# Kernel tuning notes

Hardware: AMD Instinct MI355X
Metric: run time of the kernel (lower is better)

Reference implementation:

```python
import jax, jax.numpy as jnp
from jax import lax
import numpy as np

D_MODEL = 1024
BATCH = 16
SEQ = 256
DEPTH = 4
DEC_BATCH = 4
DEC_SEQ = 1024
PAST_LEN = 256

GRID_W = 64
N_MIXERS = 3
N_MLA = (DEPTH + 2) // N_MIXERS
N_CONV = (DEPTH + 1) // N_MIXERS
N_SSD = DEPTH // N_MIXERS

MLA_HEADS = 16
QK_NOPE = 64
QK_ROPE = 32
QK_DIM = QK_NOPE + QK_ROPE
V_HEAD = 64
Q_LORA = 384
KV_LORA = 256
ROPE_AXIS = QK_ROPE // 2
ROPE_BASE = 10000.0
Q_BLOCK = 128

CONV_WIDTH = 31

SSD_INNER = 2 * D_MODEL
SSD_HEADDIM = 64
SSD_HEADS = SSD_INNER // SSD_HEADDIM
SSD_GROUPS = 4
SSD_STATE = 128
SSD_CONV = 5
SSD_CONV_DIM = SSD_INNER + 2 * SSD_GROUPS * SSD_STATE
SSD_IN_DIM = SSD_INNER + SSD_CONV_DIM + 2 * SSD_HEADS
CHUNK = 128

FFN_HIDDEN = ((8 * D_MODEL + 3 * 256 - 1) // (3 * 256)) * 256
EPS = 1e-6


def rmsnorm(x, g):
    x32 = x.astype(jnp.float32)
    y = x32 * lax.rsqrt(jnp.mean(x32 * x32, axis=-1, keepdims=True) + EPS)
    return (y * g.astype(jnp.float32)).astype(x.dtype)


def layernorm(x, g, b):
    x32 = x.astype(jnp.float32)
    xc = x32 - jnp.mean(x32, axis=-1, keepdims=True)
    y = xc * lax.rsqrt(jnp.mean(xc * xc, axis=-1, keepdims=True) + EPS)
    return (y * g.astype(jnp.float32) + b.astype(jnp.float32)).astype(x.dtype)


def adaln(cond, w, b):
    return jnp.split(jax.nn.silu(cond) @ w + b, 6, axis=-1)


def modulate(h, shift, scale):
    return h * (1 + scale) + shift


def swiglu(h, w_in, w_out):
    a, u = jnp.split(h @ w_in, 2, axis=-1)
    return (jax.nn.silu(a) * u) @ w_out


def axial_angles(n_tok):
    rows = n_tok // GRID_W
    row = jnp.repeat(jnp.arange(rows, dtype=jnp.float32), GRID_W)
    col = jnp.tile(jnp.arange(GRID_W, dtype=jnp.float32), rows)
    inv = ROPE_BASE ** (-jnp.arange(0, ROPE_AXIS, 2, dtype=jnp.float32) / ROPE_AXIS)
    return row[:, None] * inv, col[:, None] * inv


def rotate_half(x, ang):
    m = ang.shape[-1]
    cos = jnp.cos(ang)[:, None, :].astype(x.dtype)
    sin = jnp.sin(ang)[:, None, :].astype(x.dtype)
    x1, x2 = x[..., :m], x[..., m:]
    return jnp.concatenate([x1 * cos - x2 * sin, x2 * cos + x1 * sin], axis=-1)


def axial_rope(x, ang_r, ang_c):
    pe = x[..., QK_NOPE:]
    return jnp.concatenate([x[..., :QK_NOPE], rotate_half(pe[..., :ROPE_AXIS], ang_r),
                            rotate_half(pe[..., ROPE_AXIS:], ang_c)], axis=-1)


def attention(q, k, v):
    b, tq, h, dk = q.shape
    scale = dk ** -0.5
    qb = q.reshape(b, tq // Q_BLOCK, Q_BLOCK, h, dk).transpose(1, 0, 2, 3, 4)

    def block(qi):
        s = jnp.einsum('bqhd,bkhd->bhqk', qi, k).astype(jnp.float32) * scale
        p = jax.nn.softmax(s, axis=-1).astype(v.dtype)
        return jnp.einsum('bhqk,bkhd->bqhd', p, v)

    o = lax.map(block, qb)
    return o.transpose(1, 0, 2, 3, 4).reshape(b, tq, h, v.shape[-1])


def mla_queries(h, w_dq, g_q, w_uq, g_qn):
    b, t, _ = h.shape
    q = (rmsnorm(h @ w_dq, g_q) @ w_uq).reshape(b, t, MLA_HEADS, QK_DIM)
    return rmsnorm(q, g_qn)


def mla_kv_latent(h, w_dkv, g_kv):
    kv = h @ w_dkv
    return rmsnorm(kv[..., :KV_LORA], g_kv), kv[..., KV_LORA:]


def mla_keys_values(ckv, kpe, w_ukv, g_kn):
    b, s, _ = ckv.shape
    kv = (ckv @ w_ukv).reshape(b, s, MLA_HEADS, QK_NOPE + V_HEAD)
    k_pe = jnp.broadcast_to(kpe[:, :, None, :], (b, s, MLA_HEADS, QK_ROPE))
    k = jnp.concatenate([kv[..., :QK_NOPE], k_pe], axis=-1)
    return rmsnorm(k, g_kn), kv[..., QK_NOPE:]


def mla_output(q, k, v, w_o):
    b, t = q.shape[:2]
    return attention(q, k, v).reshape(b, t, MLA_HEADS * V_HEAD) @ w_o


def mla_context(h, w_dq, g_q, w_uq, w_dkv, g_kv, w_ukv, g_qn, g_kn, w_o):
    q = mla_queries(h, w_dq, g_q, w_uq, g_qn)
    ckv, kpe = mla_kv_latent(h, w_dkv, g_kv)
    k, v = mla_keys_values(ckv, kpe, w_ukv, g_kn)
    return mla_output(q, k, v, w_o), ckv, kpe


def mla_latent(h, ckv_ctx, kpe_ctx, ang_r, ang_c, w_dq, g_q, w_uq, w_dkv, g_kv, w_ukv, g_qn, g_kn, w_o):
    q = axial_rope(mla_queries(h, w_dq, g_q, w_uq, g_qn), ang_r, ang_c)
    ckv, kpe = mla_kv_latent(h, w_dkv, g_kv)
    k_l, v_l = mla_keys_values(ckv, kpe, w_ukv, g_kn)
    k_l = axial_rope(k_l, ang_r, ang_c)
    k_c, v_c = mla_keys_values(ckv_ctx, kpe_ctx, w_ukv, g_kn)
    k = jnp.concatenate([k_c, k_l], axis=1)
    v = jnp.concatenate([v_c, v_l], axis=1)
    return mla_output(q, k, v, w_o)


def depthwise_conv(x, w, b):
    pad = (w.shape[0] - 1) // 2
    y = lax.conv_general_dilated(x, w[:, None, :], window_strides=(1,), padding=[(pad, pad)],
                                 dimension_numbers=('NWC', 'WIO', 'NWC'),
                                 feature_group_count=x.shape[-1])
    return y + b


def conv_module(h, w_pw1, b_pw1, w_dw, b_dw, g_ln, b_ln, w_pw2, b_pw2):
    a, g = jnp.split(h @ w_pw1 + b_pw1, 2, axis=-1)
    u = a * jax.nn.sigmoid(g)
    u = jax.nn.silu(layernorm(depthwise_conv(u, w_dw, b_dw), g_ln, b_ln))
    return u @ w_pw2 + b_pw2


def ssd_scan(x, dt, a, bm, cm, d_skip, h0):
    f32 = jnp.float32
    b, L, H, P = x.shape
    G, N = bm.shape[-2:]
    R = H // G
    nc = L // CHUNK
    xr = x.astype(f32).reshape(b, nc, CHUNK, G, R, P)
    dtr = dt.reshape(b, nc, CHUNK, G, R)
    br = bm.astype(f32).reshape(b, nc, CHUNK, G, N)
    cr = cm.astype(f32).reshape(b, nc, CHUNK, G, N)
    a_cum = jnp.cumsum(dtr * a.reshape(G, R), axis=2)
    xdt = xr * dtr[..., None]
    ac = jnp.moveaxis(a_cum, 2, -1)
    seg = ac[..., :, None] - ac[..., None, :]
    lower = jnp.tril(jnp.ones((CHUNK, CHUNK), dtype=bool))
    lmat = jnp.exp(jnp.where(lower, seg, -jnp.inf))
    cb = jnp.einsum('bcign,bcjgn->bcgij', cr, br)
    y_diag = jnp.einsum('bcgrij,bcjgrp->bcigrp', cb[:, :, :, None] * lmat, xdt)
    decay_in = jnp.exp(a_cum[:, :, -1:] - a_cum)
    states = jnp.einsum('bcjgn,bcjgrp->bcgrpn', br, xdt * decay_in[..., None])
    chunk_decay = jnp.exp(a_cum[:, :, -1])

    def step(hc, inp):
        st, dec = inp
        return hc * dec[..., None, None] + st, hc

    h_fin, h_prev = lax.scan(step, h0.astype(f32).reshape(b, G, R, P, N),
                             (jnp.moveaxis(states, 1, 0), jnp.moveaxis(chunk_decay, 1, 0)))
    h_prev = jnp.moveaxis(h_prev, 0, 1)
    y_off = jnp.einsum('bcign,bcgrpn->bcigrp', cr, h_prev) * jnp.exp(a_cum)[..., None]
    y = y_diag + y_off + xr * d_skip.astype(f32).reshape(G, R)[..., None]
    return y.reshape(b, L, H, P).astype(x.dtype), h_fin.reshape(b, H, P, N).astype(x.dtype)


def ssd_mixer(h, h0, w_in, w_conv, b_conv, dt_bias, a_log, d_skip, g_norm, w_out):
    b, t, _ = h.shape
    zxbcdt = h @ w_in
    z = zxbcdt[..., :SSD_INNER]
    xbc = jax.nn.silu(depthwise_conv(zxbcdt[..., SSD_INNER:SSD_INNER + SSD_CONV_DIM], w_conv, b_conv))
    dt_raw = zxbcdt[..., SSD_INNER + SSD_CONV_DIM:].reshape(b, t, 2, SSD_HEADS).astype(jnp.float32)
    gn = SSD_GROUPS * SSD_STATE
    x = xbc[..., :SSD_INNER].reshape(b, t, SSD_HEADS, SSD_HEADDIM)
    bm = xbc[..., SSD_INNER:SSD_INNER + gn].reshape(b, t, SSD_GROUPS, SSD_STATE)
    cm = xbc[..., SSD_INNER + gn:].reshape(b, t, SSD_GROUPS, SSD_STATE)
    dt = jax.nn.softplus(dt_raw + dt_bias.astype(jnp.float32))
    a = -jnp.exp(a_log.astype(jnp.float32))
    flip = lambda u: jnp.flip(u, axis=1)
    y_f, s_f = ssd_scan(x, dt[:, :, 0], a[0], bm, cm, d_skip[0], h0[:, 0])
    y_b, s_b = ssd_scan(flip(x), flip(dt[:, :, 1]), a[1], flip(bm), flip(cm), d_skip[1], h0[:, 1])
    y = (y_f + flip(y_b)).reshape(b, t, SSD_INNER)
    yz = (y * jax.nn.silu(z)).reshape(b, t, SSD_GROUPS, SSD_INNER // SSD_GROUPS)
    y = rmsnorm(yz, g_norm.reshape(SSD_GROUPS, SSD_INNER // SSD_GROUPS)).reshape(b, t, SSD_INNER)
    return y @ w_out, jnp.stack([s_f, s_b], axis=1)


def setup_inputs(seed: int = 0) -> dict:
    key = jax.random.key(seed)
    ks = iter(jax.random.split(key, 48))
    f32 = jnp.float32
    D = D_MODEL

    def nrm(shape, scale=1.0):
        return jax.random.normal(next(ks), shape, f32) * scale

    def gain(shape):
        return 1.0 + nrm(shape, 0.05)

    dt0 = jnp.exp(jax.random.uniform(next(ks), (N_SSD, 2, SSD_HEADS), f32,
                                     minval=np.log(0.001), maxval=np.log(0.1)))
    return {
        'x_prompt': nrm((BATCH, SEQ, D)),
        'x_sample': nrm((DEC_BATCH, DEC_SEQ, D)),
        'cache_ckv': nrm((DEC_BATCH, N_MLA, PAST_LEN, KV_LORA)),
        'cache_kpe': nrm((DEC_BATCH, N_MLA, PAST_LEN, QK_ROPE)),
        'state_ssm': nrm((DEC_BATCH, N_SSD, 2, SSD_HEADS, SSD_HEADDIM, SSD_STATE), 0.1),
        'c': nrm((DEC_BATCH, D)),
        'c_ctx': nrm((D,)),
        'w_ada': nrm((DEPTH, D, 6 * D), 0.5 * D ** -0.5),
        'b_ada': nrm((DEPTH, 6 * D), 0.02),
        'g_norm1': gain((DEPTH, D)),
        'g_norm2': gain((DEPTH, D)),
        'mla_w_dq': nrm((N_MLA, D, Q_LORA), D ** -0.5),
        'mla_g_q': gain((N_MLA, Q_LORA)),
        'mla_w_uq': nrm((N_MLA, Q_LORA, MLA_HEADS * QK_DIM), Q_LORA ** -0.5),
        'mla_w_dkv': nrm((N_MLA, D, KV_LORA + QK_ROPE), D ** -0.5),
        'mla_g_kv': gain((N_MLA, KV_LORA)),
        'mla_w_ukv': nrm((N_MLA, KV_LORA, MLA_HEADS * (QK_NOPE + V_HEAD)), KV_LORA ** -0.5),
        'mla_g_qn': gain((N_MLA, QK_DIM)),
        'mla_g_kn': gain((N_MLA, QK_DIM)),
        'mla_w_o': nrm((N_MLA, MLA_HEADS * V_HEAD, D), (MLA_HEADS * V_HEAD) ** -0.5),
        'cv_w_pw1': nrm((N_CONV, D, 2 * D), D ** -0.5),
        'cv_b_pw1': nrm((N_CONV, 2 * D), 0.02),
        'cv_w_dw': nrm((N_CONV, CONV_WIDTH, D), CONV_WIDTH ** -0.5),
        'cv_b_dw': nrm((N_CONV, D), 0.02),
        'cv_g_ln': gain((N_CONV, D)),
# ... rest of the reference not shown
```

## Files before the change

### kernel.hip

```cpp
#include <hip/hip_runtime.h>
#include <cstdint>
#include <cstdio>

constexpr int DM = 1024, T = 8192, TP = 4096;
constexpr int NCTX = 1024;
constexpr int QL = 384, KVL = 256, ROPE = 32, NOPE = 64, QKD = 96, VH = 64, NH = 16;
constexpr int FFH = 2816;
constexpr int SSI = 2048, SSH = 32, SSP = 64, SSN = 128, SSG = 4, SSCD = 3072, SSIN = 5184;
constexpr float EPS = 1e-6f;
constexpr size_t OUT_YP = 0, OUT_CKV = 8388608, OUT_KPE = 10485760, OUT_SSM = 10747904;

__device__ __forceinline__ int cond_of_row(int r) { return r < TP ? 0 : 1 + ((r - TP) >> 10); }
__device__ __forceinline__ void row_pos(int r, int& t, int& L) { if (r < TP) { t = r & 255; L = 256; } else { t = (r - TP) & 1023; L = 1024; } }
__device__ __forceinline__ float softplus_f(float x) { return fmaxf(x, 0.f) + log1pf(expf(-fabsf(x))); }

__device__ __forceinline__ float rope_inv(int i) { return i == 0 ? 1.f : i == 1 ? 0.31622776601683794f : i == 2 ? 0.1f : i == 3 ? 0.031622776601683794f : i == 4 ? 0.01f : i == 5 ? 0.0031622776601683794f : i == 6 ? 0.001f : 0.00031622776601683794f; }

__device__ __forceinline__ int olane() { int l; asm volatile("v_mbcnt_lo_u32_b32 %0, -1, 0\n\tv_mbcnt_hi_u32_b32 %0, -1, %0" : "=v"(l)); return l; }
__device__ __forceinline__ int obid() { int b = blockIdx.x; asm volatile("" : "+s"(b)); return b; }
namespace pg8 {
#define PG8_LAS __attribute__((address_space(3)))
typedef unsigned short bf16_t;
typedef short bf16x8 __attribute__((ext_vector_type(8)));
typedef float f32x4 __attribute__((ext_vector_type(4)));
typedef unsigned u32x4 __attribute__((ext_vector_type(4)));
constexpr int BM = 256, BK = 64, HALF = 128, HTB = HALF * BK * 2  , STAGE_BYTES = 8 * HTB, NXCD = 8, WGM = 8;

__host__ __device__ __forceinline__ int lds_byte(int r, int c) { const int st = (r >> 4) * 2 + (c >> 5), rr = r & 15, cc = c & 31, ob = rr * 64 + cc * 2; return st * 1024 + (ob ^ (((ob >> 9) & 1) << 5)); }
__host__ __device__ __forceinline__ void stage_rc(int b, int& R, int& C) { const int st = b / 1024, sb = b % 1024, swz = sb ^ (((sb >> 9) & 1) << 5); R = (st >> 1) * 16 + swz / 64; C = (st & 1) * 32 + (swz % 64) / 2; }
__host__ __device__ __forceinline__ int perm32(int rho) { const int n = rho >> 4, i = rho & 15; return 8 * (i >> 2) + 4 * n + (i & 3); }

struct Unit { int pm, pn; };
struct Gemm { const bf16_t* A; const bf16_t* Bt; int M, N, K; };

struct StaticOrder {
    int nM, nN, nwg, G, c;
    __host__ __device__ void init(int M, int N, int G_, int c_) { nM = M / BM; nN = N / BM; nwg = nM * nN; G = G_; c = c_; }
    __host__ __device__ bool next(int i, Unit& u) const {
        const long L = (long)i * G + c; if (L >= nwg) return false;
        int wgid = (int)L; { const int q = nwg / NXCD, r = nwg % NXCD, xcd = wgid % NXCD, off = wgid / NXCD; wgid = (xcd < r ? xcd * (q + 1) : r * (q + 1) + (xcd - r) * q) + off; }
        const int nig = WGM * nN, gid = wgid / nig, fm = gid * WGM, gsz = (nM - fm) < WGM ? (nM - fm) : WGM;
        u.pm = fm + ((wgid % nig) % gsz); u.pn = (wgid % nig) / gsz; return true;
    }
    __device__ __forceinline__ void a_ready(const Unit&) const {}
    __device__ __forceinline__ void done(const Unit&) const {}
};
__device__ __forceinline__ unsigned cvt_pk_bf16(float lo, float hi) { unsigned r; asm volatile("v_cvt_pk_bf16_f32 %0, %1, %2" : "=v"(r) : "v"(lo), "v"(hi)); return r; }
typedef unsigned u32x2 __attribute__((ext_vector_type(2)));
#define PG8_GAS __attribute__((address_space(1)))
__device__ __forceinline__ void st16(void* p, u32x4 v) { *(PG8_GAS u32x4*)p = v; }
__device__ __forceinline__ void st16f(void* p, f32x4 v) { *(PG8_GAS f32x4*)p = v; }
__device__ __forceinline__ void st8(void* p, u32x2 v) { *(PG8_GAS u32x2*)p = v; }
__device__ __forceinline__ f32x4 ld16f(const float* p) { return *(const PG8_GAS f32x4*)p; }
__device__ __forceinline__ float ld4f(const float* p) { return *(const PG8_GAS float*)p; }
__device__ __forceinline__ float fast_sigmoid(float x) { return __builtin_amdgcn_rcpf(1.f + __builtin_amdgcn_exp2f(-1.4426950408889634f * x)); }

constexpr int SW_LD = 5632;
__device__ __forceinline__ int cond_of_pm(int pm) { return pm < 16 ? 0 : 1 + ((pm - 16) >> 2); }
__device__ __forceinline__ void stage_rstat_sw(const float* rstat, const float* sw, const Unit& u, int slot, int wid, int lane, PG8_LAS unsigned char* tabs) {
    PG8_LAS unsigned char* tab = tabs + slot * 2048;
    if (wid < 4) __builtin_amdgcn_global_load_lds((const unsigned*)(rstat + u.pm * BM + wid * 64 + lane), (PG8_LAS unsigned*)(tab + wid * 256), 4, 0, 0);
    else __builtin_amdgcn_global_load_lds((const unsigned*)(sw + (size_t)cond_of_pm(u.pm) * SW_LD + u.pn * BM + (wid - 4) * 64 + lane), (PG8_LAS unsigned*)(tab + 1024 + (wid - 4) * 256), 4, 0, 0);
}
template <int NBJ> struct EpiF32 {
    static constexpr bool PERM = false, AFTER_DRAIN = false, STAGE_IN = false;
    float* C; int ldc; const float* rstat; const float* sw;
    __device__ __forceinline__ void operator()(const f32x4 (&acc)[2][2][4][2], const Unit& u, int wr_, int wc_, int fr_, int fq_, const PG8_LAS unsigned char* tab) const {
        const int t_ = olane(), wr = wr_, wc = wc_, fr = t_ & 15, fq = t_ >> 4; (void)fr_; (void)fq_; (void)tab;
        const int row0 = u.pm * BM + wr * 64 + fr, col0 = u.pn * (HALF * NBJ) + wc * 32 + 4 * fq;
#pragma unroll
        for (int ai = 0; ai < 2; ++ai)
#pragma unroll
            for (int m = 0; m < 4; ++m) { float* rowp = C + (size_t)(row0 + ai * HALF + m * 16) * ldc + col0;
                const float rs = rstat ? __builtin_amdgcn_rsqf(ld4f(rstat + row0 + ai * HALF + m * 16) * (1.f / 1024) + 1e-6f) : 1.f; const float* swp = sw ? sw + (size_t)cond_of_pm(u.pm) * SW_LD + col0 : nullptr;
#pragma unroll
                for (int bj = 0; bj < NBJ; ++bj)
#pragma unroll
                    for (int n = 0; n < 2; ++n) { f32x4 v = acc[ai][bj][m][n] * rs; if (swp) v += ld16f(swp + bj * HALF + n * 16); st16f(rowp + bj * HALF + n * 16, v); } }
    }
};
struct EpiBf16P {
    static constexpr bool PERM = true, AFTER_DRAIN = false, STAGE_IN = false;
    bf16_t* O; int ldc;
    __device__ __forceinline__ void operator()(const f32x4 (&acc)[2][2][4][2], const Unit& u, int wr_, int wc_, int fr_, int fq_, const PG8_LAS unsigned char* tab) const {
        const int t_ = olane(), wr = wr_, wc = wc_, fr = t_ & 15, fq = t_ >> 4; (void)fr_; (void)fq_; (void)tab;
        const int row0 = u.pm * BM + wr * 64 + fr, col0 = u.pn * BM + wc * 32 + 8 * fq;
#pragma unroll
        for (int ai = 0; ai < 2; ++ai)
#pragma unroll
            for (int m = 0; m < 4; ++m) { bf16_t* rowp = O + (size_t)(row0 + ai * HALF + m * 16) * ldc + col0;
#pragma unroll
                for (int bj = 0; bj < 2; ++bj) { const f32x4 v0 = acc[ai][bj][m][0], v1 = acc[ai][bj][m][1]; u32x4 w;
                    w.x = cvt_pk_bf16(v0[0], v0[1]); w.y = cvt_pk_bf16(v0[2], v0[3]); w.z = cvt_pk_bf16(v1[0], v1[1]); w.w = cvt_pk_bf16(v1[2], v1[3]);
                    st16(rowp + bj * HALF, w); } }
    }
};
struct EpiSsdIn {
    static constexpr bool PERM = true, AFTER_DRAIN = false, STAGE_IN = true;
    bf16_t* Z; bf16_t* XP; float* DT; const float* rstat; const float* sw;
    __device__ __forceinline__ void stage_in(const Unit& u, int slot, int wid, int lane, PG8_LAS unsigned char* tabs) const { stage_rstat_sw(rstat, sw, u, slot, wid, lane, tabs); }
    __device__ __forceinline__ void operator()(const f32x4 (&acc)[2][2][4][2], const Unit& u, int wr_, int wc_, int fr_, int fq_, const PG8_LAS unsigned char* tab) const {
        const int t_ = olane(), wr = wr_, wc = wc_, fr = t_ & 15, fq = t_ >> 4; (void)fr_; (void)fq_;
        const int row0 = u.pm * BM + wr * 64 + fr;
        const PG8_LAS float* trs = (const PG8_LAS float*)tab + wr * 64 + fr; const PG8_LAS float* swp = (const PG8_LAS float*)(tab + 1024) + wc * 32 + 8 * fq;
        if (u.pn < 20) {
            bf16_t* base = u.pn < 8 ? Z : XP; const int ld = u.pn < 8 ? 2048 : 3072, colt = (u.pn < 8 ? u.pn : u.pn - 8) * BM, col0 = colt + wc * 32 + 8 * fq;
#pragma unroll
            for (int ai = 0; ai < 2; ++ai)
#pragma unroll
                for (int m = 0; m < 4; ++m) { bf16_t* rowp = base + (size_t)(row0 + ai * HALF + m * 16) * ld + col0;
                    const float rs = __builtin_amdgcn_rsqf(trs[ai * HALF + m * 16] * (1.f / 1024) + 1e-6f);
#pragma unroll
                    for (int bj = 0; bj < 2; ++bj) { const f32x4 v0 = acc[ai][bj][m][0] * rs + *(const PG8_LAS f32x4*)(swp + bj * HALF), v1 = acc[ai][bj][m][1] * rs + *(const PG8_LAS f32x4*)(swp + bj * HALF + 4); u32x4 w;
                        w.x = cvt_pk_bf16(v0[0], v0[1]); w.y = cvt_pk_bf16(v0[2], v0[3]); w.z = cvt_pk_bf16(v1[0], v1[1]); w.w = cvt_pk_bf16(v1[2], v1[3]);
                        st16(rowp + bj * HALF, w); } }
        } else if (wc < 2) {
#pragma unroll
            for (int ai = 0; ai < 2; ++ai)
#pragma unroll
                for (int m = 0; m < 4; ++m) { float* rp = DT + (size_t)(row0 + ai * HALF + m * 16) * 64 + wc * 32 + 8 * fq;
                    const float rs = __builtin_amdgcn_rsqf(trs[ai * HALF + m * 16] * (1.f / 1024) + 1e-6f);
                    st16f(rp, acc[ai][0][m][0] * rs + *(const PG8_LAS f32x4*)swp); st16f(rp + 4, acc[ai][0][m][1] * rs + *(const PG8_LAS f32x4*)(swp + 4)); }
        }
    }
};
template <int MODE> struct EpiGlu {
    static constexpr bool PERM = false, AFTER_DRAIN = false, STAGE_IN = true;
    bf16_t* O; int ldo; const float* bias; int H; const float* rstat; const float* sw;
    __device__ __forceinline__ void stage_in(const Unit& u, int slot, int wid, int lane, PG8_LAS unsigned char* tabs) const { stage_rstat_sw(rstat, sw, u, slot, wid, lane, tabs); }
    __device__ __forceinline__ void operator()(const f32x4 (&acc)[2][2][4][2], const Unit& u, int wr_, int wc_, int fr_, int fq_, const PG8_LAS unsigned char* tab) const {
        const int t_ = olane(), wr = wr_, wc = wc_, fr = t_ & 15, fq = t_ >> 4; (void)fr_; (void)fq_;
        const int row0 = u.pm * BM + wr * 64 + fr;
#pragma unroll
        for (int bj = 0; bj < 2; ++bj) {
            const int f0 = 16 * (8 * u.pn + 4 * bj + wc) + 4 * fq;
            f32x4 ba = (f32x4){0.f, 0.f, 0.f, 0.f}, bu = ba;
            if (MODE == 1) { ba = ld16f(bias + f0); bu = ld16f(bias + H + f0); }
            { const PG8_LAS float* swp = (const PG8_LAS float*)(tab + 1024) + bj * HALF + wc * 32 + 4 * fq; ba += *(const PG8_LAS f32x4*)swp; bu += *(const PG8_LAS f32x4*)(swp + 16); }
#pragma unroll
            for (int ai = 0; ai < 2; ++ai)
#pragma unroll
                for (int m = 0; m < 4; ++m) { const float rs = __builtin_amdgcn_rsqf(((const PG8_LAS float*)tab)[ai * HALF + wr * 64 + m * 16 + fr] * (1.f / 1024) + 1e-6f);
                    const f32x4 a = acc[ai][bj][m][0] * rs + ba, g = acc[ai][bj][m][1] * rs + bu; float o[4];
#pragma unroll
                    for (int j = 0; j < 4; ++j) o[j] = MODE == 0 ? a[j] * fast_sigmoid(a[j]) * g[j] : a[j] * fast_sigmoid(g[j]);
                    u32x2 w; w.x = cvt_pk_bf16(o[0], o[1]); w.y = cvt_pk_bf16(o[2], o[3]);
                    st8(O + (size_t)(row0 + ai * HALF + m * 16) * ldo + f0, w); }
        }
    }
};
template <int NBJ> struct EpiResid {
    static constexpr bool PERM = false, AFTER_DRAIN = false, STAGE_IN = false;
    const float* xlo; const float* xhi; float* xout; const float* mods_l; int g_off; const float* bias;
    bf16_t* XG; const float* GT; float* stat;
    __device__ __forceinline__ void operator()(const f32x4 (&acc)[2][2][4][2], const Unit& u, int wr_, int wc_, int fr_, int fq_, const PG8_LAS unsigned char* tab) const {
        const int t_ = olane(), wr = wr_, wc = wc_, fr = t_ & 15, fq = t_ >> 4; (void)fr_; (void)fq_; (void)tab;
        const int cond = u.pm < 16 ? 0 : 1 + ((u.pm - 16) >> 2);
        const float* gate = mods_l + (size_t)cond * 6144 + g_off; const float* xin = u.pm < 16 ? xlo : xhi;
        const int row0 = u.pm * BM + wr * 64 + fr, col0 = u.pn * (HALF * NBJ) + wc * 32 + 4 * fq;
        float ss[2][4];
#pragma unroll
        for (int ai = 0; ai < 2; ++ai)
#pragma unroll
            for (int m = 0; m < 4; ++m) ss[ai][m] = 0.f;
        const float* gt = XG ? GT + (size_t)cond * 1024 : nullptr;
#pragma unroll
        for (int bj = 0; bj < NBJ; ++bj)
#pragma unroll
            for (int n = 0; n < 2; ++n) { const int c = col0 + bj * HALF + n * 16; const f32x4 g4 = ld16f(gate + c);
                const f32x4 b4 = bias ? ld16f(bias + c) : (f32x4){0.f, 0.f, 0.f, 0.f};
                f32x4 G4 = (f32x4){0.f, 0.f, 0.f, 0.f}; if (XG) G4 = ld16f(gt + c);
#pragma unroll
                for (int ai = 0; ai < 2; ++ai)
#pragma unroll
                    for (int m = 0; m < 4; ++m) { const size_t off = (size_t)(row0 + ai * HALF + m * 16) * 1024 + c;
                        const f32x4 xo = ld16f(xin + off); const f32x4 xn = xo + g4 * (acc[ai][bj][m][n] + b4); st16f(xout + off, xn);
                        if (XG) { const f32x4 xg = xn * G4; u32x2 w; w.x = cvt_pk_bf16(xg[0], xg[1]); w.y = cvt_pk_bf16(xg[2], xg[3]); st8(XG + off, w);
                            ss[ai][m] += (xn[0] * xn[0] + xn[1] * xn[1]) + (xn[2] * xn[2] + xn[3] * xn[3]); } } }
        if (XG) {
#pragma unroll
            for (int ai = 0; ai < 2; ++ai)
#pragma unroll
                for (int m = 0; m < 4; ++m) { float s = ss[ai][m];
                    s += __builtin_bit_cast(float, __builtin_amdgcn_ds_bpermute((t_ ^ 16) << 2, __builtin_bit_cast(int, s)));
                    s += __builtin_bit_cast(float, __builtin_amdgcn_ds_bpermute((t_ ^ 32) << 2, __builtin_bit_cast(int, s)));
                    if (fq == 0) atomicAdd(stat + row0 + ai * HALF + m * 16, s); }
        }
    }
};
template <class Epi, class Sched, bool ALIGN_EPI = false, bool SP2 = false, bool HALFN = false>
__device__ __forceinline__ void gemm_phase(PG8_LAS unsigned char* lds, const Gemm g, const Sched& S, const Epi& E, const int wave_in) {
    const int tid = wave_in * 64 + olane(), wid = __builtin_amdgcn_readfirstlane(tid >> 6), lane = tid & 63, wr = wid >> 2, wc = wid & 3, fr = lane & 15, fq = lane >> 4;
    const int K = g.K, nt = K / BK;
    unsigned voffA[2], voffB[2];
#pragma unroll
    for (int i = 0; i < 2; ++i) { int R, C; stage_rc(tid * 16 + i * 8192, R, C); const int Rb = Epi::PERM ? ((R & ~31) + perm32(R & 31)) : R;
        voffA[i] = (unsigned)(R * K + C) * 2u; voffB[i] = (unsigned)(Rb * K + C) * 2u; }
    const size_t kstep = (size_t)(BK * 2);
    const size_t hstep = (size_t)HALF * K * 2;
    const size_t tstep = 2 * hstep;
    const size_t bstep = HALFN ? hstep : tstep;
    static_assert(!HALFN || SP2, "HALFN is written for the SP2 loop only");
    const unsigned ldsw = (unsigned)wid * 1024u;
    const int aoff = lds_byte(wr * 64 + fr, fq * 8), boff = lds_byte(wc * 32 + fr, fq * 8);
#define PG8_SA(b, h) (((b) * 2 + (h)) * HTB)
#define PG8_SB(b, h) ((4 + (b) * 2 + (h)) * HTB)
#define PG8_STAGE(bufoff, gbase, voff) do { _Pragma("unroll") for (int _i = 0; _i < 2; ++_i) \
        __builtin_amdgcn_global_load_lds((const unsigned*)((const char*)(gbase) + (voff)[_i]), (PG8_LAS unsigned*)(lds + (bufoff) + ldsw + _i * 8192), 16, 0, 0); } while (0)
#define PG8_LDA(dst, b, h) do { _Pragma("unroll") for (int m = 0; m < 4; ++m) _Pragma("unroll") for (int k = 0; k < 2; ++k) dst[m][k] = *(const PG8_LAS bf16x8*)(lds + PG8_SA(b, h) + aoff + m * 2048 + k * 1024); } while (0)
#define PG8_LDB(dst, b, h) do { _Pragma("unroll") for (int n = 0; n < 2; ++n) _Pragma("unroll") for (int k = 0; k < 2; ++k) dst[n][k] = *(const PG8_LAS bf16x8*)(lds + PG8_SB(b, h) + boff + n * 2048 + k * 1024); } while (0)
#define PG8_MMA(ai, bj, At, Bt) do { __builtin_amdgcn_s_setprio(1); _Pragma("unroll") for (int m = 0; m < 4; ++m) _Pragma("unroll") for (int n = 0; n < 2; ++n) _Pragma("unroll") for (int k = 0; k < 2; ++k) \
        acc[ai][bj][m][n] = __builtin_amdgcn_mfma_f32_16x16x32_bf16(Bt[n][k], At[m][k], acc[ai][bj][m][n], 0, 0, 0); __builtin_amdgcn_s_setprio(0); } while (0)
#define PG8_WAIT_V(n) asm volatile("s_waitcnt vmcnt(" #n ")" ::: "memory")
#define PG8_WAIT_L(n) asm volatile("s_waitcnt lgkmcnt(" #n ")" ::: "memory")
#define PG8_BAR __builtin_amdgcn_s_barrier()
#define PG8_SCHED __builtin_amdgcn_sched_barrier(0)
    Unit cur, nxt; int ui = 0;
    if (!S.next(0, cur)) return;
    f32x4 acc[2][2][4][2];
#pragma unroll
    for (int a = 0; a < 2; ++a)
#pragma unroll
        for (int b = 0; b < 2; ++b)
#pragma unroll
            for (int m = 0; m < 4; ++m)
#pragma unroll
                for (int n = 0; n < 2; ++n) acc[a][b][m][n] = (f32x4){0.f, 0.f, 0.f, 0.f};
    bf16x8 At[4][2], B0[2][2], B1[2][2];
    const char* cA = (const char*)g.A + (size_t)cur.pm * tstep; const char* cB = (const char*)g.Bt + (size_t)cur.pn * bstep;
    S.a_ready(cur);
    if constexpr (Epi::STAGE_IN) E.stage_in(cur, 0, wid, lane, lds + STAGE_BYTES);
// ... 159 lines not shown
    XcdBarrier b; b.bar = bar; b.x = xb_xcc_id(); b.st = st;
    if (threadIdx.x == 0) (void)xb_add(&bar[XB_XCNT(b.x)], 1u);
    return b;
}
__device__ __forceinline__ void xcd_barrier_complete(unsigned* bar, unsigned x, unsigned& nloc, unsigned& nx) {
    const unsigned G = gridDim.x * gridDim.y * gridDim.z;
    unsigned sum, cnt, mine, sp = 0u;
    for (;;) {
        sum = 0u; cnt = 0u; mine = 0u;
#pragma unroll
        for (unsigned j = 0; j < 16; ++j) { const unsigned c = xb_ld(&bar[XB_XCNT(j)]); sum += c; cnt += (c > 0u) ? 1u : 0u; mine = (j == x) ? c : mine; }
        if (sum == G) break;
        __builtin_amdgcn_s_sleep(1);
        if ((++sp & 255u) == 0u) { if (xb_ld(&bar[XB_TMO])) break; if (sp > XB_SPIN_CAP) { atomicAdd(&bar[XB_TMO], 1u); break; } }
    }
    nloc = mine > 0u ? mine : 1u; nx = cnt > 0u ? cnt : 1u;
}

__device__ __forceinline__ void xcd_barrier(const XcdBarrier& b) {
    asm volatile("s_waitcnt vmcnt(0)" ::: "memory");
    __syncthreads();
    if (threadIdx.x == 0) {
        unsigned* bar = b.bar;
        __builtin_amdgcn_s_waitcnt(0);
        unsigned nloc = b.st[0], nx = b.st[1];
        if (nloc == 0u) { xcd_barrier_complete(bar, b.x, nloc, nx); b.st[0] = nloc; b.st[1] = nx; }
        const unsigned old = xb_add(&bar[XB_XSUB(b.x)], 1u);
        const unsigned gen = old / nloc;
        if (old + 1u == (gen + 1u) * nloc) {
            __builtin_amdgcn_fence(__ATOMIC_RELEASE, "agent");
            asm volatile("s_waitcnt vmcnt(0)" ::: "memory");
            const unsigned og = xb_add(&bar[XB_TOP], 1u);
            const unsigned tg = og / nx;
            if (og + 1u == (tg + 1u) * nx) xb_add(&bar[XB_TOPGEN], 1u);
            else XB_SPIN(xb_ld(&bar[XB_TOPGEN]) == tg, bar);
            __builtin_amdgcn_fence(__ATOMIC_ACQUIRE, "agent");
            xb_add(&bar[XB_XGEN(b.x)], 1u);
            asm volatile("s_waitcnt vmcnt(0)" ::: "memory");
        } else {
            XB_SPIN(xb_ld(&bar[XB_XGEN(b.x)]) == gen, bar);
            __builtin_amdgcn_fence(__ATOMIC_ACQUIRE, "agent");
            asm volatile("s_waitcnt vmcnt(0)" ::: "memory");
        }
    }
    __syncthreads();
}

struct Frame {
    LAS unsigned char* lds; int tid, lane, wave, vcu, G, gw, NGW, bx;
    volatile LAS unsigned* PT;
};
constexpr int PT_OUT = 38, PT_WS = 39;
__device__ __forceinline__ const float* ldp(volatile LAS unsigned* PT, int k) {
    const unsigned lo = __builtin_amdgcn_readfirstlane(PT[2 * k]), hi = __builtin_amdgcn_readfirstlane(PT[2 * k + 1]);
    return (const float*)(((unsigned long long)hi << 32) | lo);
}
#define INP(k) ldp(F.PT, (k))
#define WSP ((unsigned char*)ldp(F.PT, PT_WS))
#define OUTP ((float*)ldp(F.PT, PT_OUT))
enum InIdx { I_XP = 0, I_XS, I_CCKV, I_CKPE, I_SSM, I_C, I_CCTX, I_WADA, I_BADA, I_GN1, I_GN2, I_WDQ, I_GQ, I_WUQ, I_WDKV, I_GKV, I_WUKV, I_GQN, I_GKN, I_WO,
             I_CVW1, I_CVB1, I_CVWD, I_CVBD, I_CVGL, I_CVBL, I_CVW2, I_CVB2, I_SSWI, I_SSWC, I_SSBC, I_SSDTB, I_SSAL, I_SSD, I_SSGN, I_SSWO, I_FFWI, I_FFWO };
__device__ __forceinline__ float shx(float v, int lane, int o) { return __builtin_bit_cast(float, __builtin_amdgcn_ds_bpermute((lane ^ o) << 2, __builtin_bit_cast(int, v))); }
__device__ __forceinline__ float wsum(float v, int lane) {
#pragma unroll
    for (int o = 1; o < 64; o <<= 1) v += shx(v, lane, o);
    return v;
}
constexpr float QSCALE = 0.10206207261596577f * 1.4426950408889634f;

struct P0Item { const float* W; bf16* WT; int K, N, mode, H, roff, k0, n0; };
__device__ __forceinline__ void p0_item_load(const P0Item& J, int lane, v4f (&t)[8]) {
#pragma unroll
    for (int i = 0; i < 8; ++i) t[i] = *(const GAS v4f*)(J.W + (size_t)(J.k0 + 8 * i + (lane >> 3)) * J.N + J.n0 + 4 * (lane & 7));
}
__device__ __forceinline__ void p0_item_finish(const P0Item& J, int lane, const v4f (&t)[8], LAS float* scr) {
#pragma unroll
    for (int i = 0; i < 8; ++i) { LAS float* d = scr + (8 * i + (lane >> 3)) * 33 + 4 * (lane & 7); d[0] = t[i].x; d[1] = t[i].y; d[2] = t[i].z; d[3] = t[i].w; }
    LDS_WAIT(); asm volatile("" ::: "memory");
    const int c = lane & 7;
#pragma unroll
    for (int j = 0; j < 4; ++j) { const int n = (lane >> 3) + 8 * j, col = J.n0 + n; const LAS float* s = scr + (8 * c) * 33 + n;
        int drow;
        if (J.mode == 0) drow = J.roff + col;
        else { const int f = col < J.H ? col : col - J.H; drow = 32 * (f >> 4) + (f & 15) + (col < J.H ? 0 : 16); }
        v4u o; o.x = pk2(s[0 * 33], s[1 * 33]); o.y = pk2(s[2 * 33], s[3 * 33]); o.z = pk2(s[4 * 33], s[5 * 33]); o.w = pk2(s[6 * 33], s[7 * 33]);
        *(GAS v4u*)(J.WT + (size_t)drow * J.K + J.k0 + 8 * c) = o; }
    LDS_WAIT(); asm volatile("" ::: "memory");
}
__device__ __forceinline__ void p0_job(int q, int& inp, size_t& soff, int& K, int& N, size_t& doff, int& mode, int& H, int& roff) {
    mode = 0; H = 0; roff = 0; soff = 0;
    if (q < 10) { const int j = q / 5, t = q % 5; const size_t wb = W_MLA + (size_t)j * MLA_WB;
        if (t == 0) { inp = I_WDQ; soff = (size_t)j * 1024 * 384; K = 1024; N = 384; doff = wb + MW_CAT; }
        else if (t == 1) { inp = I_WDKV; soff = (size_t)j * 1024 * 288; K = 1024; N = 288; doff = wb + MW_CAT; roff = 384; }
        else if (t == 2) { inp = I_WUQ; soff = (size_t)j * 384 * 1536; K = 384; N = 1536; doff = wb + MW_UQ; }
        else if (t == 3) { inp = I_WUKV; soff = (size_t)j * 256 * 2048; K = 256; N = 2048; doff = wb + MW_UKV; }
        else { inp = I_WO; soff = (size_t)j * 1024 * 1024; K = 1024; N = 1024; doff = wb + MW_O; } }
    else if (q == 10) { inp = I_CVW1; K = 1024; N = 2048; doff = W_CV1; mode = 1; H = 1024; }
    else if (q == 11) { inp = I_CVW2; K = 1024; N = 1024; doff = W_CV2; }
    else if (q == 12) { inp = I_SSWI; K = 1024; N = 5184; doff = W_SSI; }
    else if (q == 13) { inp = I_SSWO; K = 2048; N = 1024; doff = W_SSO; }
    else { const int l = (q - 14) >> 1, t = (q - 14) & 1;
        if (t == 0) { inp = I_FFWI; soff = (size_t)l * 1024 * 5632; K = 1024; N = 5632; doff = W_FF + (size_t)l * FF_WB + FW_IN; mode = 1; H = 2816; }
        else { inp = I_FFWO; soff = (size_t)l * 2816 * 1024; K = 2816; N = 1024; doff = W_FF + (size_t)l * FF_WB + FW_OUT; } }
}
constexpr int P0_NITEMS = 2 * ((1024 / 64) * (384 / 32) + (1024 / 64) * (288 / 32) + (384 / 64) * (1536 / 32) + (256 / 64) * (2048 / 32) + (1024 / 64) * (1024 / 32))
                        + (1024 / 64) * (2048 / 32) + (1024 / 64) * (1024 / 32) + (1024 / 64) * (5184 / 32) + (2048 / 64) * (1024 / 32)
                        + 4 * ((1024 / 64) * (5632 / 32) + (2816 / 64) * (1024 / 32));
__device__ __forceinline__ void p0_prologue(Frame& F) {
    unsigned char* ws = WSP;
    LAS float* s = (LAS float*)F.lds;
    for (int i = F.tid; i < 5 * 1024; i += NTHR) { const int cc = i >> 10, k = i & 1023; const float v = cc == 0 ? INP(I_CCTX)[k] : INP(I_C)[(cc - 1) * 1024 + k]; s[i] = v / (1.f + expf(-v)); }
    __syncthreads();
    float* mods = (float*)(ws + WS_MODS);
    for (int it = F.bx; it < 192; it += F.G) {
        const int l = it / 48, r = it % 48, cb = r / 16, ks = r % 16, n = cb * 2048 + 4 * F.tid;
        const float* W = INP(I_WADA) + (size_t)l * 1024 * 6144 + (size_t)(ks * 64) * 6144 + n;
        v4f acc[5];
#pragma unroll
        for (int cc = 0; cc < 5; ++cc) acc[cc] = (v4f){0.f, 0.f, 0.f, 0.f};
#pragma unroll 1
        for (int kb = 0; kb < 64; kb += 16) {
            v4f wv[16];
#pragma unroll
            for (int k = 0; k < 16; ++k) wv[k] = *(const GAS v4f*)(W + (size_t)(kb + k) * 6144);
#pragma unroll
            for (int k = 0; k < 16; ++k)
#pragma unroll
                for (int cc = 0; cc < 5; ++cc) acc[cc] += wv[k] * s[cc * 1024 + ks * 64 + kb + k];
        }
        LAS float* tbl = s + 5 * 1024;
        __syncthreads();
#pragma unroll
        for (int cc = 0; cc < 5; ++cc) *(LAS v4f*)(tbl + cc * 2048 + 4 * F.tid) = acc[cc];
        __syncthreads();
        const float* bp = INP(I_BADA) + l * 6144 + cb * 2048;
#pragma unroll
        for (int q = 0; q < 4; ++q) { const int col = q * 512 + F.tid; const float bb = ks == 0 ? bp[col] : 0.f;
#pragma unroll
            for (int cc = 0; cc < 5; ++cc) atomicAdd(&mods[((size_t)l * 5 + cc) * 6144 + cb * 2048 + col], tbl[cc * 2048 + col] + bb); }
    }
    __syncthreads();
    LAS float* scr = (LAS float*)(F.lds + F.wave * 8448);
    for (int it = F.gw; it < P0_NITEMS; it += 2 * F.NGW) {
        P0Item J[2]; bool have1 = it + F.NGW < P0_NITEMS;
#pragma unroll
        for (int e = 0; e < 2; ++e) {
            int r = e == 0 ? it : (have1 ? it + F.NGW : it), inp = 0, K = 64, N = 32, mode = 0, H = 0, roff = 0; size_t soff = 0, doff = 0;
#pragma unroll 1
            for (int q = 0; q < 22; ++q) { p0_job(q, inp, soff, K, N, doff, mode, H, roff); const int ni = (K / 64) * (N / 32); if (r < ni) break; r -= ni; }
            const int nblk = N / 32;
            J[e].W = INP(inp) + soff; J[e].WT = (bf16*)(ws + doff); J[e].K = K; J[e].N = N; J[e].mode = mode; J[e].H = H; J[e].roff = roff; J[e].k0 = 64 * (r / nblk); J[e].n0 = 32 * (r % nblk);
        }
        v4f t0[8], t1[8];
        p0_item_load(J[0], F.lane, t0); p0_item_load(J[1], F.lane, t1);
        p0_item_finish(J[0], F.lane, t0, scr);
        if (have1) p0_item_finish(J[1], F.lane, t1, scr);
    }
    for (int it = F.gw; it < 384; it += F.NGW) {
        bf16* rowp = it < 192 ? (bf16*)(ws + W_MLA + (it / 96) * MLA_WB + MW_CAT) + (size_t)(672 + it % 96) * 1024 : (bf16*)(ws + W_SSI) + (size_t)(5184 + it - 192) * 1024;
        const v4u z = {0u, 0u, 0u, 0u}; ((GAS v4u*)rowp)[F.lane] = z; ((GAS v4u*)rowp)[64 + F.lane] = z;
    }
    for (int it = F.gw; it < 2048; it += F.NGW) {
        const int j = it >> 10, rr = it & 1023, b = rr >> 8, sq = rr & 255;
        const v4f v = ((const GAS v4f*)(INP(I_CCKV) + (((size_t)b * 2 + j) * 256 + sq) * 256))[F.lane];
        v2u o; o.x = pk2(v.x, v.y); o.y = pk2(v.z, v.w);
        ((GAS v2u*)((bf16*)(ws + WS_CKV + j * CKV_B) + (size_t)(T + rr) * 256))[F.lane] = o;
    }
// ... 611 lines not shown
```

Before: 1.773 ms.

## Permute GLU weight rows so epilogue writes 16-byte bf16 stores

Changes how the GLU (SwiGLU and conv GLU) weight columns are permuted during weight preparation. Each lane now owns 8 contiguous output features across the two bj sub-tiles, so the epilogue can pack them into a single 16-byte store instead of two 8-byte stores. The epilogue also hoists the rsqrt row scales and bias/shift loads out of the inner loops and batches the exp2/rcp sigmoid math. The bias indexing and the weight permutation have to stay consistent, so any mistake in the mapping would silently corrupt results.

```diff
diff --git a/kernel.hip b/kernel.hip
--- a/kernel.hip
+++ b/kernel.hip
@@ -54,6 +54,17 @@
 __device__ __forceinline__ f32x4 ld16f(const float* p) { return *(const PG8_GAS f32x4*)p; }
 __device__ __forceinline__ float ld4f(const float* p) { return *(const PG8_GAS float*)p; }
 __device__ __forceinline__ float fast_sigmoid(float x) { return __builtin_amdgcn_rcpf(1.f + __builtin_amdgcn_exp2f(-1.4426950408889634f * x)); }
+__device__ __forceinline__ unsigned cvt_pk_bf16_p(float lo, float hi) { unsigned r; asm("v_cvt_pk_bf16_f32 %0, %1, %2" : "=v"(r) : "v"(lo), "v"(hi)); return r; }
+template <int MODE> __device__ __forceinline__ void glu8(const f32x4 a0, const f32x4 g0, const f32x4 a1, const f32x4 g1, f32x4& o0, f32x4& o1) {
+    const f32x4 t0 = (MODE == 0 ? a0 : g0) * -1.4426950408889634f, t1 = (MODE == 0 ? a1 : g1) * -1.4426950408889634f;
+    f32x4 e0, e1, r0, r1;
+#pragma unroll
+    for (int j = 0; j < 4; ++j) { e0[j] = __builtin_amdgcn_exp2f(t0[j]); e1[j] = __builtin_amdgcn_exp2f(t1[j]); }
+    const f32x4 d0 = e0 + 1.f, d1 = e1 + 1.f;
+#pragma unroll
+    for (int j = 0; j < 4; ++j) { r0[j] = __builtin_amdgcn_rcpf(d0[j]); r1[j] = __builtin_amdgcn_rcpf(d1[j]); }
+    if (MODE == 0) { o0 = a0 * g0 * r0; o1 = a1 * g1 * r1; } else { o0 = a0 * r0; o1 = a1 * r1; }
+}
 
 constexpr int SW_LD = 5632;
 __device__ __forceinline__ int cond_of_pm(int pm) { return pm < 16 ? 0 : 1 + ((pm - 16) >> 2); }
@@ -131,22 +142,35 @@
     __device__ __forceinline__ void operator()(const f32x4 (&acc)[2][2][4][2], const Unit& u, int wr_, int wc_, int fr_, int fq_, const PG8_LAS unsigned char* tab) const {
         const int t_ = olane(), wr = wr_, wc = wc_, fr = t_ & 15, fq = t_ >> 4; (void)fr_; (void)fq_;
         const int row0 = u.pm * BM + wr * 64 + fr;
+        float rs[2][4];
+#pragma unroll
+        for (int ai = 0; ai < 2; ++ai)
+#pragma unroll
+            for (int m = 0; m < 4; ++m) rs[ai][m] = ((const PG8_LAS float*)tab)[ai * HALF + wr * 64 + m * 16 + fr];
+#pragma unroll
+        for (int ai = 0; ai < 2; ++ai)
+#pragma unroll
+            for (int m = 0; m < 4; ++m) rs[ai][m] = __builtin_amdgcn_rsqf(rs[ai][m] * (1.f / 1024) + 1e-6f);
+        const unsigned ldb = (unsigned)ldo * 2u;
+        unsigned char* Ob = (unsigned char*)O;
+        const int f0 = 128 * u.pn + 32 * wc + 8 * fq;
+        f32x4 ba[2], bu[2];
 #pragma unroll
         for (int bj = 0; bj < 2; ++bj) {
-            const int f0 = 16 * (8 * u.pn + 4 * bj + wc) + 4 * fq;
-            f32x4 ba = (f32x4){0.f, 0.f, 0.f, 0.f}, bu = ba;
-            if (MODE == 1) { ba = ld16f(bias + f0); bu = ld16f(bias + H + f0); }
-            { const PG8_LAS float* swp = (const PG8_LAS float*)(tab + 1024) + bj * HALF + wc * 32 + 4 * fq; ba += *(const PG8_LAS f32x4*)swp; bu += *(const PG8_LAS f32x4*)(swp + 16); }
-#pragma unroll
-            for (int ai = 0; ai < 2; ++ai)
-#pragma unroll
-                for (int m = 0; m < 4; ++m) { const float rs = __builtin_amdgcn_rsqf(((const PG8_LAS float*)tab)[ai * HALF + wr * 64 + m * 16 + fr] * (1.f / 1024) + 1e-6f);
-                    const f32x4 a = acc[ai][bj][m][0] * rs + ba, g = acc[ai][bj][m][1] * rs + bu; float o[4];
-#pragma unroll
-                    for (int j = 0; j < 4; ++j) o[j] = MODE == 0 ? a[j] * fast_sigmoid(a[j]) * g[j] : a[j] * fast_sigmoid(g[j]);
-                    u32x2 w; w.x = cvt_pk_bf16(o[0], o[1]); w.y = cvt_pk_bf16(o[2], o[3]);
-                    st8(O + (size_t)(row0 + ai * HALF + m * 16) * ldo + f0, w); }
-        }
+            ba[bj] = (f32x4){0.f, 0.f, 0.f, 0.f}; bu[bj] = ba[bj];
+            if (MODE == 1) { ba[bj] = ld16f(bias + f0 + 4 * bj); bu[bj] = ld16f(bias + H + f0 + 4 * bj); }
+            const PG8_LAS float* swp = (const PG8_LAS float*)(tab + 1024) + bj * HALF + wc * 32 + 4 * fq; ba[bj] += *(const PG8_LAS f32x4*)swp; bu[bj] += *(const PG8_LAS f32x4*)(swp + 16);
+        }
+        const unsigned ob = (unsigned)row0 * ldb + (unsigned)f0 * 2u;
+#pragma unroll
+        for (int ai = 0; ai < 2; ++ai)
+#pragma unroll
+            for (int m = 0; m < 4; ++m) {
+                const f32x4 a0 = acc[ai][0][m][0] * rs[ai][m] + ba[0], g0 = acc[ai][0][m][1] * rs[ai][m] + bu[0];
+                const f32x4 a1 = acc[ai][1][m][0] * rs[ai][m] + ba[1], g1 = acc[ai][1][m][1] * rs[ai][m] + bu[1];
+                f32x4 o0, o1; glu8<MODE>(a0, g0, a1, g1, o0, o1);
+                u32x4 w; w.x = cvt_pk_bf16_p(o0[0], o0[1]); w.y = cvt_pk_bf16_p(o0[2], o0[3]); w.z = cvt_pk_bf16_p(o1[0], o1[1]); w.w = cvt_pk_bf16_p(o1[2], o1[3]);
+                st16(Ob + (size_t)(ob + (unsigned)(ai * HALF + m * 16) * ldb), w); }
     }
 };
 template <int NBJ> struct EpiResid {
@@ -472,7 +496,7 @@
     for (int j = 0; j < 4; ++j) { const int n = (lane >> 3) + 8 * j, col = J.n0 + n; const LAS float* s = scr + (8 * c) * 33 + n;
         int drow;
         if (J.mode == 0) drow = J.roff + col;
-        else { const int f = col < J.H ? col : col - J.H; drow = 32 * (f >> 4) + (f & 15) + (col < J.H ? 0 : 16); }
+        else { const int f = col < J.H ? col : col - J.H; drow = 256 * (f >> 7) + 128 * ((f >> 2) & 1) + 32 * ((f >> 5) & 3) + (col < J.H ? 0 : 16) + 4 * ((f >> 3) & 3) + (f & 3); }
         v4u o; o.x = pk2(s[0 * 33], s[1 * 33]); o.y = pk2(s[2 * 33], s[3 * 33]); o.z = pk2(s[4 * 33], s[5 * 33]); o.w = pk2(s[6 * 33], s[7 * 33]);
         *(GAS v4u*)(J.WT + (size_t)drow * J.K + J.k0 + 8 * c) = o; }
     LDS_WAIT(); asm volatile("" ::: "memory");
```

Result: no change. 1.740 ms (-1.8%).
